# Kernel optimization log

Hardware: AMD Instinct MI355X
Metric: run time of the kernel (lower is better)

The kernel has to match this reference:

```python
"""Hybrid interleaved decoder trunk: 4 layers cycling three causal token mixers.

Layer i uses mixer (i mod 3): 0 = multi-head latent attention (low-rank q / kv
compression, decoupled rotary key), 1 = DSA-style sparse attention (lightweight
ReLU indexer, per-query top-k, gathered keys), 2 = sliding-window GQA (window 128)
with learned per-head attention sinks, computed in banded 128-query blocks.
Every layer is a single pre-RMSNorm sub-layer: ONE combined input projection
produces the mixer's streams, 4 memory cross-attention query heads and a SiLU
gate path of the full branch width (self heads ++ memory heads); the
concatenated head outputs are multiplied by SiLU(gate) and passed through ONE
output projection, then added to the residual. A single T5 relative-position
bias table (32 log-spaced buckets x 32 heads) is shared by all layers and added
to the logits of the DSA and sliding-window mixers. A final RMSNorm is applied.

Inputs:  x (BATCH, SEQ, D_MODEL), mem (BATCH, 256, D_MODEL), parameters.
Output:  (BATCH, SEQ, D_MODEL).
"""
import math
import jax, jax.numpy as jnp
from jax import lax
import numpy as np

D_MODEL = 2048
BATCH = 8
SEQ = 2048
DEPTH = 4

N_MIXERS = 3
EPS = 1e-6
BLOCK = 128
NEG_INF = -1e30

N_BUCKETS = 32
MAX_DISTANCE = 128
N_BIAS_HEADS = 32

MEM_LEN = 256
MEM_HEADS = 4
MEM_HEAD_DIM = 256
MEM_WIDTH = MEM_HEADS * MEM_HEAD_DIM

SELF_WIDTH = D_MODEL
BRANCH_WIDTH = SELF_WIDTH + MEM_WIDTH

A_HEADS = 16
A_Q_LORA = 1536
A_KV_LORA = 512
A_NOPE = 128
A_ROPE = 64
A_V = 128
ROPE_THETA = 10000.0
A_IN = A_Q_LORA + A_KV_LORA + A_ROPE + MEM_WIDTH + BRANCH_WIDTH

B_HEADS = N_BIAS_HEADS
B_KV_HEADS = 4
B_HEAD_DIM = 64
IDX_HEADS = 16
IDX_DIM = 64
IDX_TOPK_MAX = 256
B_IN = (B_HEADS * B_HEAD_DIM + 2 * B_KV_HEADS * B_HEAD_DIM + IDX_HEADS * IDX_DIM
        + IDX_DIM + IDX_HEADS + MEM_WIDTH + BRANCH_WIDTH)

C_HEADS = N_BIAS_HEADS
C_KV_HEADS = 4
C_HEAD_DIM = 64
WINDOW = 128
C_IN = C_HEADS * C_HEAD_DIM + 2 * C_KV_HEADS * C_HEAD_DIM + MEM_WIDTH + BRANCH_WIDTH

N_A = (DEPTH + 2) // 3
N_B = (DEPTH + 1) // 3
N_C = DEPTH // 3


def _rmsnorm(x, g):
    xf = x.astype(jnp.float32)
    y = xf * lax.rsqrt(jnp.mean(xf * xf, axis=-1, keepdims=True) + EPS)
    return (y * g.astype(jnp.float32)).astype(x.dtype)


def _split(h, sizes):
    offs = [int(v) for v in np.cumsum(sizes)[:-1]]
    return jnp.split(h, offs, axis=-1)


def _rope(x):
    S, d = x.shape[1], x.shape[-1]
    inv = 1.0 / (ROPE_THETA ** (jnp.arange(0, d, 2, dtype=jnp.float32) / d))
    ang = jnp.arange(S, dtype=jnp.float32)[:, None] * inv[None, :]
    if x.ndim == 4:
        ang = ang[:, None, :]
    cos, sin = jnp.cos(ang), jnp.sin(ang)
    xf = x.astype(jnp.float32)
    x1, x2 = xf[..., : d // 2], xf[..., d // 2:]
    return jnp.concatenate([x1 * cos - x2 * sin, x2 * cos + x1 * sin], axis=-1).astype(x.dtype)


def _t5_bucket(rel):
    n = jnp.maximum(rel, 0)
    max_exact = N_BUCKETS // 2
    nf = jnp.maximum(n, 1).astype(jnp.float32)
    large = max_exact + (jnp.log(nf / max_exact) / math.log(MAX_DISTANCE / max_exact)
                         * (N_BUCKETS - max_exact)).astype(jnp.int32)
    large = jnp.minimum(large, N_BUCKETS - 1)
    return jnp.where(n < max_exact, n, large)


def _to_blocks(t):
    B, S = t.shape[0], t.shape[1]
    return t.reshape((B, S // BLOCK, BLOCK) + t.shape[2:]).swapaxes(0, 1)


def _from_blocks(o):
    nb, B = o.shape[0], o.shape[1]
    return o.swapaxes(0, 1).reshape((B, nb * BLOCK) + o.shape[3:])


def _mla_branch(h, w_in, q_norm, w_uq, kv_norm, w_ukv):
    B, S, _ = h.shape
    nb = S // BLOCK
    c_q, c_kv, k_rope, mq, gate = _split(h @ w_in, [A_Q_LORA, A_KV_LORA, A_ROPE, MEM_WIDTH, BRANCH_WIDTH])
    q = (_rmsnorm(c_q, q_norm) @ w_uq).reshape(B, S, A_HEADS, A_NOPE + A_ROPE)
    kv = (_rmsnorm(c_kv, kv_norm) @ w_ukv).reshape(B, S, A_HEADS, A_NOPE + A_V)
    q_nope, q_rope = q[..., :A_NOPE], _rope(q[..., A_NOPE:])
    k_nope, v = kv[..., :A_NOPE], kv[..., A_NOPE:]
    k_rope = _rope(k_rope)
    scale = (A_NOPE + A_ROPE) ** -0.5
    key_idx = jnp.arange(S)

    def block(args):
        qn, qr, start = args
        s = (jnp.einsum('bqhd,bkhd->bhqk', qn, k_nope, preferred_element_type=jnp.float32)
             + jnp.einsum('bqhd,bkd->bhqk', qr, k_rope, preferred_element_type=jnp.float32)) * scale
        causal = (start + jnp.arange(BLOCK))[:, None] >= key_idx[None, :]
        p = jax.nn.softmax(jnp.where(causal, s, NEG_INF), axis=-1)
        return jnp.einsum('bhqk,bkhd->bqhd', p.astype(v.dtype), v)

    o = lax.map(block, (_to_blocks(q_nope), _to_blocks(q_rope), jnp.arange(nb) * BLOCK))
    return _from_blocks(o).reshape(B, S, A_HEADS * A_V), mq, gate


def _dsa_branch(h, w_in, rel_bias):
    B, S, _ = h.shape
    nb = S // BLOCK
    k_top = min(IDX_TOPK_MAX, S // 4)
    G = B_HEADS // B_KV_HEADS
    q, k, v, iq, ik, iw, mq, gate = _split(h @ w_in, [
        B_HEADS * B_HEAD_DIM, B_KV_HEADS * B_HEAD_DIM, B_KV_HEADS * B_HEAD_DIM,
        IDX_HEADS * IDX_DIM, IDX_DIM, IDX_HEADS, MEM_WIDTH, BRANCH_WIDTH])
    q = q.reshape(B, S, B_KV_HEADS, G, B_HEAD_DIM)
    k = k.reshape(B, S, B_KV_HEADS, B_HEAD_DIM)
    v = v.reshape(B, S, B_KV_HEADS, B_HEAD_DIM)
    iq = iq.reshape(B, S, IDX_HEADS, IDX_DIM)
    key_idx = jnp.arange(S)
    gather = jax.vmap(lambda t, i: t[i])

    def block(args):
        qb, iqb, iwb, start = args
        qi = start + jnp.arange(BLOCK)
        dots = jnp.einsum('bqhd,bkd->bqhk', iqb, ik, preferred_element_type=jnp.float32) * IDX_DIM ** -0.5
        score = jnp.einsum('bqhk,bqh->bqk', jax.nn.relu(dots), iwb.astype(jnp.float32)) * IDX_HEADS ** -0.5
        score = jnp.where(qi[:, None] >= key_idx[None, :], score, NEG_INF)
        _, sel = lax.top_k(score, k_top)
        kg = gather(k, sel)
        vg = gather(v, sel)
        rel = qi[None, :, None] - sel
        bias = rel_bias[_t5_bucket(rel)].astype(jnp.float32)
        bias = bias.reshape(B, BLOCK, k_top, B_KV_HEADS, G).transpose(0, 1, 3, 4, 2)
        s = jnp.einsum('bqgjd,bqkgd->bqgjk', qb, kg, preferred_element_type=jnp.float32) * B_HEAD_DIM ** -0.5 + bias
        s = jnp.where((rel >= 0)[:, :, None, None, :], s, NEG_INF)
        p = jax.nn.softmax(s, axis=-1)
        return jnp.einsum('bqgjk,bqkgd->bqgjd', p.astype(vg.dtype), vg)

    o = lax.map(block, (_to_blocks(q), _to_blocks(iq), _to_blocks(iw), jnp.arange(nb) * BLOCK))
    return _from_blocks(o).reshape(B, S, B_HEADS * B_HEAD_DIM), mq, gate


def _swa_branch(h, w_in, sinks, rel_bias):
    B, S, _ = h.shape
    nb = S // BLOCK
    G = C_HEADS // C_KV_HEADS
    q, k, v, mq, gate = _split(h @ w_in, [
        C_HEADS * C_HEAD_DIM, C_KV_HEADS * C_HEAD_DIM, C_KV_HEADS * C_HEAD_DIM, MEM_WIDTH, BRANCH_WIDTH])
    q = q.reshape(B, S, C_KV_HEADS, G, C_HEAD_DIM)

    def band(t):
        tb = t.reshape(B, nb, BLOCK, C_KV_HEADS, C_HEAD_DIM)
        prev = jnp.concatenate([jnp.zeros_like(tb[:, :1]), tb[:, :-1]], axis=1)
        return jnp.concatenate([prev, tb], axis=2).swapaxes(0, 1)

    qi = jnp.arange(BLOCK)
    kj = jnp.arange(2 * BLOCK)
    rel = qi[:, None] + BLOCK - kj[None, :]
    in_window = (rel >= 0) & (rel < WINDOW)
    bias = rel_bias[_t5_bucket(rel)].astype(jnp.float32)
    bias = bias.reshape(BLOCK, 2 * BLOCK, C_KV_HEADS, G).transpose(2, 3, 0, 1)
    sink = sinks.astype(jnp.float32).reshape(C_KV_HEADS, G)[None, :, :, None, None]
    scale = C_HEAD_DIM ** -0.5

    def block(args):
        qb, kb, vb, start = args
        valid = in_window & ((start - BLOCK + kj) >= 0)[None, :]
        s = jnp.einsum('bqgjd,bkgd->bgjqk', qb, kb, preferred_element_type=jnp.float32) * scale + bias
        s = jnp.where(valid, s, NEG_INF)
        m = jnp.maximum(jnp.max(s, axis=-1, keepdims=True), sink)
        e = jnp.exp(s - m)
        p = e / (jnp.sum(e, axis=-1, keepdims=True) + jnp.exp(sink - m))
        return jnp.einsum('bgjqk,bkgd->bqgjd', p.astype(vb.dtype), vb)

    o = lax.map(block, (_to_blocks(q), band(k), band(v), jnp.arange(nb) * BLOCK))
    return _from_blocks(o).reshape(B, S, C_HEADS * C_HEAD_DIM), mq, gate


def _memory_attention(mq, mem_kv):
    B, S, _ = mq.shape
    mk, mv = jnp.split(mem_kv, 2, axis=-1)
    mq = mq.reshape(B, S, MEM_HEADS, MEM_HEAD_DIM)
    mk = mk.reshape(B, -1, MEM_HEADS, MEM_HEAD_DIM)
    mv = mv.reshape(B, -1, MEM_HEADS, MEM_HEAD_DIM)
    s = jnp.einsum('bqhd,bkhd->bhqk', mq, mk, preferred_element_type=jnp.float32) * MEM_HEAD_DIM ** -0.5
    p = jax.nn.softmax(s, axis=-1)
    return jnp.einsum('bhqk,bkhd->bqhd', p.astype(mv.dtype), mv).reshape(B, S, MEM_WIDTH)


def setup_inputs(seed: int = 0) -> dict:
    key = jax.random.key(seed)
    ks = jax.random.split(key, 16)
    nrm = jax.random.normal
    f32 = jnp.float32
    return {
        "x": nrm(ks[0], (BATCH, SEQ, D_MODEL), f32),
        "mem": nrm(ks[1], (BATCH, MEM_LEN, D_MODEL), f32),
        "norm_in": 1.0 + 0.02 * nrm(ks[2], (DEPTH, D_MODEL), f32),
        "final_norm": 1.0 + 0.02 * nrm(ks[3], (D_MODEL,), f32),
        "mem_norm": 1.0 + 0.02 * nrm(ks[4], (D_MODEL,), f32),
        "rel_bias": 0.2 * nrm(ks[5], (N_BUCKETS, N_BIAS_HEADS), f32),
        "w_in_a": nrm(ks[6], (N_A, D_MODEL, A_IN), f32) * D_MODEL ** -0.5,
        "a_q_norm": 1.0 + 0.02 * nrm(ks[7], (N_A, A_Q_LORA), f32),
        "w_uq": nrm(ks[8], (N_A, A_Q_LORA, A_HEADS * (A_NOPE + A_ROPE)), f32) * A_Q_LORA ** -0.5,
        "a_kv_norm": 1.0 + 0.02 * nrm(ks[9], (N_A, A_KV_LORA), f32),
        "w_ukv": nrm(ks[10], (N_A, A_KV_LORA, A_HEADS * (A_NOPE + A_V)), f32) * A_KV_LORA ** -0.5,
        "w_in_b": nrm(ks[11], (N_B, D_MODEL, B_IN), f32) * D_MODEL ** -0.5,
        "w_in_c": nrm(ks[12], (N_C, D_MODEL, C_IN), f32) * D_MODEL ** -0.5,
        "c_sinks": nrm(ks[13], (N_C, C_HEADS), f32),
        "w_mem_kv": nrm(ks[14], (DEPTH, D_MODEL, 2 * MEM_WIDTH), f32) * D_MODEL ** -0.5,
        "w_out": nrm(ks[15], (DEPTH, BRANCH_WIDTH, D_MODEL), f32) * BRANCH_WIDTH ** -0.5,
    }


def reference(x, mem, norm_in, final_norm, mem_norm, rel_bias, w_in_a, a_q_norm, w_uq,
              a_kv_norm, w_ukv, w_in_b, w_in_c, c_sinks, w_mem_kv, w_out):
    mem_n = _rmsnorm(mem, mem_norm)
    for i in range(DEPTH):
        h = _rmsnorm(x, norm_in[i])
        kind, j = i % N_MIXERS, i // N_MIXERS
        if kind == 0:
            self_out, mq, gate = _mla_branch(h, w_in_a[j], a_q_norm[j], w_uq[j], a_kv_norm[j], w_ukv[j])
        elif kind == 1:
            self_out, mq, gate = _dsa_branch(h, w_in_b[j], rel_bias)
        else:
            self_out, mq, gate = _swa_branch(h, w_in_c[j], c_sinks[j], rel_bias)
        mem_out = _memory_attention(mq, mem_n @ w_mem_kv[i])
        y = jnp.concatenate([self_out, mem_out], axis=-1) * jax.nn.silu(gate)
        x = x + y @ w_out[i]
    return _rmsnorm(x, final_norm)
```

## Files before the change

### kernel.hip

```cpp
#include <hip/hip_runtime.h>
#include <hip/hip_cooperative_groups.h>
#include <stdint.h>
namespace cg = cooperative_groups;

typedef unsigned short u16;
typedef __attribute__((ext_vector_type(8))) short bf16x8;
typedef __attribute__((ext_vector_type(4))) short s16x4;
typedef __attribute__((ext_vector_type(16))) float f32x16;
typedef __attribute__((ext_vector_type(4))) float f32x4;
typedef __attribute__((ext_vector_type(2))) float f32x2;
typedef __attribute__((ext_vector_type(4))) unsigned u32x4;
typedef __attribute__((ext_vector_type(2))) unsigned u32x2;
typedef __attribute__((ext_vector_type(2))) __bf16 bf16x2_t;
typedef short v4i16_t __attribute__((ext_vector_type(4)));
#define DI __device__ __forceinline__
#define MFMA(a, b, c) __builtin_amdgcn_mfma_f32_32x32x16_bf16((a), (b), (c), 0, 0, 0)

constexpr int SEQ = 2048, NTOK = 16384;
constexpr int LDS_LUT = 133120, LDS_ITEM = LDS_LUT + 32 * 528, LDS_BYTES = LDS_ITEM + 64;
constexpr float LOG2E = 1.4426950408889634f;
constexpr float NEGV = -1e30f;
constexpr float Y_SCALE = 16.f, WOUT_SCALE = 256.f, CQ_SCALE = 16.f, WUQ_SCALE = 256.f, H_SCALE = 16.f, WIN_SCALE = 256.f;

constexpr size_t OFF_Y = 0;
// ... 360 lines not shown
DI void run_gemm(const u16* A, int lda, const u16* Bt, int M, int N, int K, const Epi& e, char* smem, int nA = 0, int uA = 0, int uB = 0) {
  __syncthreads();
  pg8::Gemm g{A, Bt, M, N, K, lda};
  pg8::StaticOrder S; S.init(M, N, gridDim.x, blockIdx.x);
  if (nA > 0 && (int)gridDim.x > nA && nA * uA + ((int)gridDim.x - nA) * uB == S.nwg) { S.nA = nA; S.uA = uA; S.uB = uB; }
  pg8::gemm_phase<FP8>(( __attribute__((address_space(3))) unsigned char*)smem, g, S, e);
  __syncthreads();
}

typedef __attribute__((address_space(3))) unsigned* lds_u32p;
template <int OFF> DI void rd4(bf16x8 (&f)[4], unsigned addr) {
  asm volatile("ds_read_b128 %0, %4 offset:%5\n\tds_read_b128 %1, %4 offset:%6\n\tds_read_b128 %2, %4 offset:%7\n\tds_read_b128 %3, %4 offset:%8\n\ts_waitcnt lgkmcnt(0)"
               : "=&v"(f[0]), "=&v"(f[1]), "=&v"(f[2]), "=&v"(f[3]) : "v"(addr), "i"(OFF), "i"(OFF + 32), "i"(OFF + 64), "i"(OFF + 96) : "memory");
}
template <int OFF> DI void rdv8(s16x4 (&v)[8], unsigned addr) {
  asm volatile("ds_read_b64_tr_b16 %0, %8 offset:%9\n\tds_read_b64_tr_b16 %1, %8 offset:%10\n\tds_read_b64_tr_b16 %2, %8 offset:%11\n\tds_read_b64_tr_b16 %3, %8 offset:%12\n\t"
               "ds_read_b64_tr_b16 %4, %8 offset:%13\n\tds_read_b64_tr_b16 %5, %8 offset:%14\n\tds_read_b64_tr_b16 %6, %8 offset:%15\n\tds_read_b64_tr_b16 %7, %8 offset:%16\n\ts_waitcnt lgkmcnt(0)"
               : "=&v"(v[0]), "=&v"(v[1]), "=&v"(v[2]), "=&v"(v[3]), "=&v"(v[4]), "=&v"(v[5]), "=&v"(v[6]), "=&v"(v[7])
               : "v"(addr), "i"(OFF), "i"(OFF + 512), "i"(OFF + 1024), "i"(OFF + 1536), "i"(OFF + 2048), "i"(OFF + 2560), "i"(OFF + 3072), "i"(OFF + 3584) : "memory");
}
template <int KSTR, int ND, int N>
DI f32x16 s_block(unsigned kaddr, const bf16x8* qf) {
  const f32x16 z16 = {0.f, 0.f, 0.f, 0.f, 0.f, 0.f, 0.f, 0.f, 0.f, 0.f, 0.f, 0.f, 0.f, 0.f, 0.f, 0.f};
  bf16x8 f[4];
  rd4<N * 32 * KSTR>(f, kaddr);
  f32x16 a = MFMA(f[0], qf[0], z16); a = MFMA(f[1], qf[1], a); a = MFMA(f[2], qf[2], a); a = MFMA(f[3], qf[3], a);
  if constexpr (ND > 4) { rd4<N * 32 * KSTR + 128>(f, kaddr); a = MFMA(f[0], qf[4], a); a = MFMA(f[1], qf[5], a); a = MFMA(f[2], qf[6], a); a = MFMA(f[3], qf[7], a); }
  if constexpr (ND > 8) { rd4<N * 32 * KSTR + 256>(f, kaddr); a = MFMA(f[0], qf[8], a); a = MFMA(f[1], qf[9], a); a = MFMA(f[2], qf[10], a); a = MFMA(f[3], qf[11], a); }
  if constexpr (ND > 12) { rd4<N * 32 * KSTR + 384>(f, kaddr); a = MFMA(f[0], qf[12], a); a = MFMA(f[1], qf[13], a); a = MFMA(f[2], qf[14], a); a = MFMA(f[3], qf[15], a); }
  return a;
}
template <int CB> DI void pv_block(f32x16& o, unsigned vaddr, const bf16x8 (&pb)[2][2]) {
  s16x4 v[8];
  rdv8<CB * 4096>(v, vaddr);
#pragma unroll
  for (int q = 0; q < 4; ++q) {
    const bf16x8 vf = {v[2 * q][0], v[2 * q][1], v[2 * q][2], v[2 * q][3], v[2 * q + 1][0], v[2 * q + 1][1], v[2 * q + 1][2], v[2 * q + 1][3]};
    o = MFMA(vf, pb[q >> 1][q & 1], o);
  }
}
template <int DQK, int W1, int DV, int VW, int MODE>
DI void attn_core(const u16* __restrict__ k1, int ldk1, const u16* __restrict__ k2, int ldk2, const u16* __restrict__ vsrc, int ldv,
                  int kv_len, int kbase0, int ntiles, const u16* qrow, int tq, int tq0, float c2, int vcb0, u16* yrow,
                  const u16* grow, const unsigned* maskrow, const float* lutw, float bias_far, float m_init, float l_init, char* smem) {
  constexpr int KSTR = DQK * 2 + 16, KCH = DQK / 8;
  constexpr int ND = DQK / 16, NCB = DV / 32, BUF = 64 * KSTR + (VW / 32) * 4096;
  constexpr int NKI = KSTR / 16, NVI = VW / 8;
  static_assert(ND % 4 == 0 && NCB <= 4, "fragment batches");
  int tid0 = threadIdx.x; asm volatile("" : "+v"(tid0));
  const int lane = tid0 & 63, r32 = lane & 31, hi = lane >> 5;
  const int wv = __builtin_amdgcn_readfirstlane(tid0 >> 6);
  const unsigned lds0 = (unsigned)(uintptr_t)smem;
  bf16x8 qf[ND];
#pragma unroll
  for (int d0 = 0; d0 < ND; ++d0) qf[d0] = *(const bf16x8*)(qrow + d0 * 16 + hi * 8);
  f32x16 o[NCB];
#pragma unroll
  for (int cb = 0; cb < NCB; ++cb)
#pragma unroll
    for (int r = 0; r < 16; ++r) o[cb][r] = 0.f;
  float m = m_init, l = (hi == 0) ? l_init : 0.f;
  const unsigned klane = (unsigned)(r32 * KSTR + hi * 16);
  const unsigned vlane = (unsigned)(64 * KSTR + vcb0 * 4096 + ((lane >> 4) & 1) * 32 + (lane & 3) * 8 + (4 * hi + ((lane & 15) >> 2)) * 64);
  unsigned mwn[2] = {0u, 0u};
  constexpr int NKS = (NKI + 7) / 8, NVS = (NVI + 7) / 8;
  const u16* kptr[NKS]; int kstr[NKS]; const u16* vptr[NVS];
  if (MODE != 2) {
    int ln = threadIdx.x & 63; asm volatile("" : "+v"(ln));
#pragma unroll
    for (int ii = 0; ii < NKS; ++ii) {
      const int i = wv + 8 * ii, ob = i * 1024 + ln * 16, row = ob / KSTR;
      int c = (ob - row * KSTR) >> 4; c = (c >= KCH) ? 0 : c;
      const bool seg1 = c < W1 / 8;
      kptr[ii] = seg1 ? (k1 + ((kbase0 + row) * ldk1 + c * 8)) : (k2 + ((kbase0 + row) * ldk2 + (c - W1 / 8) * 8));
      kstr[ii] = seg1 ? 64 * ldk1 : 64 * ldk2;
    }
#pragma unroll
    for (int ii = 0; ii < NVS; ++ii) {
      const int i = wv + 8 * ii, ob = i * 1024 + ln * 16, cbk = ob >> 12, row = (ob & 4095) >> 6, cw = (ob & 63) >> 4;
      vptr[ii] = vsrc + ((kbase0 + row) * ldv + (cbk * 4 + cw) * 8);
    }
  }
  auto stage_tile = [&](int kb, int buf) {
    const unsigned bofs = (unsigned)(buf * BUF);
    if (MODE != 2) {
#pragma unroll
      for (int ii = 0; ii < NKS; ++ii) {
        const int i = wv + 8 * ii;
        if (i < NKI) { __builtin_amdgcn_global_load_lds((const unsigned*)kptr[ii], (lds_u32p)(smem + bofs + i * 1024), 16, 0, 0); kptr[ii] += kstr[ii]; }
      }
#pragma unroll
      for (int ii = 0; ii < NVS; ++ii) {
        const int i = wv + 8 * ii;
        if (i < NVI) { __builtin_amdgcn_global_load_lds((const unsigned*)vptr[ii], (lds_u32p)(smem + bofs + 64 * KSTR + i * 1024), 16, 0, 0); vptr[ii] += 64 * ldv; }
      }
    } else {
      int ln = threadIdx.x & 63; asm volatile("" : "+v"(ln));
#pragma unroll
      for (int ii = 0; ii < NKS; ++ii) {
        const int i = wv + 8 * ii;
        if (i < NKI) {
          const int ob = i * 1024 + ln * 16, row = ob / KSTR;
          int c = (ob - row * KSTR) >> 4; c = (c >= KCH) ? 0 : c;
          int key = kb + row; key = key < 0 ? 0 : (key >= kv_len ? kv_len - 1 : key);
          const u16* src = (c < W1 / 8) ? (k1 + (key * ldk1 + c * 8)) : (k2 + (key * ldk2 + (c - W1 / 8) * 8));
          __builtin_amdgcn_global_load_lds((const unsigned*)src, (lds_u32p)(smem + bofs + i * 1024), 16, 0, 0);
        }
      }
#pragma unroll
      for (int ii = 0; ii < NVS; ++ii) {
        const int i = wv + 8 * ii;
        if (i < NVI) {
          const int ob = i * 1024 + ln * 16, cbk = ob >> 12, row = (ob & 4095) >> 6, cw = (ob & 63) >> 4;
          int key = kb + row; key = key < 0 ? 0 : (key >= kv_len ? kv_len - 1 : key);
          __builtin_amdgcn_global_load_lds((const unsigned*)(vsrc + (key * ldv + (cbk * 4 + cw) * 8)), (lds_u32p)(smem + bofs + 64 * KSTR + i * 1024), 16, 0, 0);
        }
      }
    }
    if (MODE == 1) { mwn[0] = maskrow[(kb >> 5)]; mwn[1] = maskrow[(kb >> 5) + 1]; }
  };
  stage_tile(kbase0, 0);
  asm volatile("s_waitcnt vmcnt(0)" ::: "memory");
  __syncthreads();
  for (int t = 0; t < ntiles; ++t) {
    const int kb = kbase0 + t * 64;
    const unsigned bufa = lds0 + (unsigned)((t & 1) * BUF);
    const unsigned mw0 = mwn[0], mw1 = mwn[1];
    if (t + 1 < ntiles) stage_tile(kb + 64, (t + 1) & 1);
    if (!(MODE == 0 && kb > tq0 + 31)) {
      f32x16 s[2];
      s[0] = s_block<KSTR, ND, 0>(bufa + klane, qf);
      s[1] = s_block<KSTR, ND, 1>(bufa + klane, qf);
      if (MODE == 0) {
        s[0] = s[0] * c2; s[1] = s[1] * c2;
        if (__builtin_amdgcn_readfirstlane((int)(kb + 63 > tq0))) {
#pragma unroll
          for (int n = 0; n < 2; ++n)
#pragma unroll
            for (int i = 0; i < 16; ++i) { const int key = kb + 32 * n + crow(i, hi); if (key > tq) s[n][i] = NEGV; }
        }
      } else if (MODE == 1) {
        const bool far = (tq0 - (kb + 63)) >= 128;
#pragma unroll
        for (int n = 0; n < 2; ++n) {
          const unsigned wb = (n ? mw1 : mw0) >> (4 * hi);
          if (far) {
#pragma unroll
            for (int i = 0; i < 16; ++i) {
              const float v = fmaf(s[n][i], c2, bias_far);
              s[n][i] = ((wb >> ((i & 3) + 8 * (i >> 2))) & 1u) ? v : NEGV;
            }
          } else {
#pragma unroll
            for (int i = 0; i < 16; ++i) {
              const int key = kb + 32 * n + crow(i, hi);
              int rel = tq - key; rel = rel < 0 ? 0 : (rel > 128 ? 128 : rel);
              const float v = fmaf(s[n][i], c2, lutw[rel]);
              s[n][i] = ((wb >> ((i & 3) + 8 * (i >> 2))) & 1u) ? v : NEGV;
            }
          }
        }
      } else if (MODE == 2) {
#pragma unroll
        for (int n = 0; n < 2; ++n)
#pragma unroll
          for (int i = 0; i < 16; ++i) {
            const int key = kb + 32 * n + crow(i, hi), rel = tq - key;
            const bool ok = ((unsigned)rel < 128u) && (key >= 0);
            const float v = fmaf(s[n][i], c2, lutw[rel & 127]);
            s[n][i] = ok ? v : NEGV;
          }
      } else {
#pragma unroll
        for (int n = 0; n < 2; ++n)
#pragma unroll
          for (int i = 0; i < 16; ++i) s[n][i] *= c2;
      }
      float mx = s[0][0];
#pragma unroll
      for (int i = 1; i < 16; ++i) mx = fmaxf(mx, s[0][i]);
#pragma unroll
      for (int i = 0; i < 16; ++i) mx = fmaxf(mx, s[1][i]);
      mx = xhalf_max(mx);
      if (__any(mx - m > 8.0f)) {
        const float mnew = fmaxf(m, mx), alpha = __builtin_amdgcn_exp2f(m - mnew);
        m = mnew; l *= alpha;
#pragma unroll
        for (int cb = 0; cb < NCB; ++cb)
#pragma unroll
          for (int r = 0; r < 16; ++r) o[cb][r] *= alpha;
      }
      {
        const float nm = -m;
        f32x16 e0 = s[0] + nm, e1 = s[1] + nm;
#pragma unroll
        for (int i = 0; i < 16; ++i) { e0[i] = __builtin_amdgcn_exp2f(e0[i]); e1[i] = __builtin_amdgcn_exp2f(e1[i]); }
        s[0] = e0; s[1] = e1;
        const f32x16 sm = e0 + e1;
        typedef __attribute__((ext_vector_type(8))) float f32x8;
        const f32x8 h8 = sm.lo + sm.hi;
        const f32x4 h4 = h8.lo + h8.hi;
        const f32x2 h2 = h4.lo + h4.hi;
        l += h2[0] + h2[1];
      }
      bf16x8 pb[2][2];
#pragma unroll
      for (int n = 0; n < 2; ++n)
#pragma unroll
        for (int s2 = 0; s2 < 2; ++s2) {
          u32x4 pw = {pk2(s[n][8 * s2 + 0], s[n][8 * s2 + 1]), pk2(s[n][8 * s2 + 2], s[n][8 * s2 + 3]),
                      pk2(s[n][8 * s2 + 4], s[n][8 * s2 + 5]), pk2(s[n][8 * s2 + 6], s[n][8 * s2 + 7])};
          pb[n][s2] = __builtin_bit_cast(bf16x8, pw);
        }
      pv_block<0>(o[0], bufa + vlane, pb);
      if constexpr (NCB > 1) pv_block<1>(o[1], bufa + vlane, pb);
      if constexpr (NCB > 2) pv_block<2>(o[2], bufa + vlane, pb);
      if constexpr (NCB > 3) pv_block<3>(o[3], bufa + vlane, pb);
    }
    asm volatile("s_waitcnt vmcnt(0)" ::: "memory");
    __syncthreads();
  }
  const float inv = __builtin_amdgcn_rcpf(xhalf_sum(l));
#pragma unroll
  for (int cb = 0; cb < NCB; ++cb)
#pragma unroll
    for (int g = 0; g < 4; ++g) {
      const int dv = 32 * cb + 8 * g + 4 * hi;
      const u32x2 gg = *(const u32x2*)(grow + dv);
      float gv[4] = {bf2f(gg[0] & 0xffffu), bf2f(gg[0] >> 16), bf2f(gg[1] & 0xffffu), bf2f(gg[1] >> 16)};
      float ov[4];
#pragma unroll
      for (int j = 0; j < 4; ++j) {
        const float sg = gv[j] * __builtin_amdgcn_rcpf(1.f + __builtin_amdgcn_exp2f(-LOG2E * gv[j]));
        ov[j] = o[cb][4 * g + j] * inv * sg;
      }
      *(unsigned*)((unsigned char*)yrow + dv) = pk4_fp8(ov[0] * Y_SCALE, ov[1] * Y_SCALE, ov[2] * Y_SCALE, ov[3] * Y_SCALE);
      __builtin_amdgcn_sched_barrier(0);
    }
}

DI unsigned ordkey(float f) { const unsigned b = __float_as_uint(f); return b ^ ((unsigned)((int)b >> 31) | 0x80000000u); }
DI void indexer_phase(const u16* __restrict__ P, unsigned* __restrict__ mask) {
  int tidx = threadIdx.x; asm volatile("" : "+v"(tidx));
  const int lane = tidx & 63, r32 = lane & 31, hi = lane >> 5;
  const int gw = blockIdx.x * 8 + (tidx >> 6), nw = gridDim.x * 8;
  for (int base = 0, pass = 0; base < 8192; base += nw, ++pass) {
    const int item = (pass & 1) ? base + (nw - 1 - gw) : base + gw;
    if (item >= 8192) continue;
    const int b = item & 7, t0 = (1023 - (item >> 3)) * 2;
    const size_t brow = (size_t)b * SEQ;
    const int g = (r32 >> 2) & 1, head = 4 * (r32 >> 3) + (r32 & 3);
    bf16x8 aq[4];
#pragma unroll
    for (int s = 0; s < 4; ++s) aq[s] = *(const bf16x8*)(P + (brow + t0 + g) * 7808 + 2560 + head * 64 + 16 * s + 8 * hi);
    float wv[16];
    {
      const u32x4 w0 = *(const u32x4*)(P + (brow + t0 + hi) * 7808 + 3648), w1 = *(const u32x4*)(P + (brow + t0 + hi) * 7808 + 3656);
#pragma unroll
      for (int j = 0; j < 4; ++j) { wv[2 * j] = bf2f(w0[j] & 0xffffu); wv[2 * j + 1] = bf2f(w0[j] >> 16); wv[8 + 2 * j] = bf2f(w1[j] & 0xffffu); wv[8 + 2 * j + 1] = bf2f(w1[j] >> 16); }
    }
    const int tme = t0 + hi, kbmax = (t0 + 1) >> 5;
    unsigned sc[64];
#pragma unroll
    for (int kb = 0; kb < 64; ++kb) {
      unsigned u = 0u;
      if (kb <= kbmax) {
        f32x16 a;
#pragma unroll
        for (int r = 0; r < 16; ++r) a[r] = 0.f;
        const u16* kp = P + (brow + 32 * kb + r32) * 7808 + 3584 + 8 * hi;
#pragma unroll
        for (int s = 0; s < 4; ++s) { const bf16x8 bk = *(const bf16x8*)(kp + 16 * s); a = MFMA(aq[s], bk, a); }
        float v = 0.f;
#pragma unroll
        for (int i = 0; i < 16; ++i) v = fmaf(wv[i], fmaxf(a[i], 0.f), v);
        u = (32 * kb + r32 <= tme) ? ordkey(v) : 0u;
      }
      sc[kb] = u;
    }
    const int target = (tme + 1 < 256) ? tme + 1 : 256;
    unsigned T = 0u;
    for (int bit = 31; bit >= 0; --bit) {
      const unsigned Tp = T | (1u << bit);
      int cnt = 0;
#pragma unroll
      for (int kb = 0; kb < 64; ++kb) cnt += (sc[kb] >= Tp) ? 1 : 0;
#pragma unroll
      for (int o = 16; o; o >>= 1) cnt += __shfl_xor(cnt, o);
      if (cnt >= target) T = Tp;
    }
    unsigned w0 = 0u, w1 = 0u;
#pragma unroll
    for (int kb = 0; kb < 64; ++kb) {
      const bool pred = (sc[kb] >= T) && (sc[kb] != 0u);
      const unsigned long long bal = __ballot(pred);
      const unsigned wd = (unsigned)(bal >> (32 * hi));
      if ((kb & 31) == r32) { if (kb < 32) w0 = wd; else w1 = wd; }
    }
    mask[(brow + tme) * 64 + r32] = w0;
    mask[(brow + tme) * 64 + 32 + r32] = w1;
  }
}

DI void gbar(unsigned* cnt, unsigned target) {
  asm volatile("s_waitcnt vmcnt(0)" ::: "memory");
  __syncthreads();
  if (threadIdx.x == 0) {
    __builtin_amdgcn_fence(__ATOMIC_RELEASE, "agent");
    asm volatile("s_waitcnt vmcnt(0)" ::: "memory");
    __hip_atomic_fetch_add(cnt, 1u, __ATOMIC_RELAXED, __HIP_MEMORY_SCOPE_AGENT);
    while (__hip_atomic_load(cnt, __ATOMIC_RELAXED, __HIP_MEMORY_SCOPE_AGENT) < target) __builtin_amdgcn_s_sleep(1);
    __builtin_amdgcn_fence(__ATOMIC_ACQUIRE, "agent");
    asm volatile("s_waitcnt vmcnt(0)" ::: "memory");
  }
  __syncthreads();
}
#define GSYNC() do { ++bar_gen; gbar(BAR, bar_gen * gridDim.x); } while (0)
__global__ void __launch_bounds__(512, 2) mega(Params p) {
  cg::grid_group grid = cg::this_grid();
  extern __shared__ __attribute__((aligned(16))) char smem[];
  volatile int* s_item = (volatile int*)(smem + LDS_ITEM);
  char* ws = p.ws;
  unsigned char* Y8 = (unsigned char*)(ws + OFF_Y);
  u16* WIN8 = (u16*)(ws + OFF_WIN + 19922944);
  unsigned char* CQ8 = (unsigned char*)(ws + OFF_Y + 67108864);     u16* H = (u16*)(ws + OFF_H); u16* Cb = (u16*)(ws + OFF_Y); u16* Qb = (u16*)(ws + OFF_H);
  u16* KV = (u16*)(ws + OFF_KV); u16* MG = (u16*)(ws + OFF_MG); u16* KR = (u16*)(ws + OFF_KR); u16* Pb = (u16*)(ws + OFF_P);
  u16* WIN = (u16*)(ws + OFF_WIN); u16* WUQ = (u16*)(ws + OFF_WUQ); u16* WUKV = (u16*)(ws + OFF_WUKV); u16* WOUT = (u16*)(ws + OFF_WOUT);
  u16* WMEMALL = (u16*)(ws + OFF_KV); u16* MEMN = (u16*)(ws + OFF_MEMN); u16* MEMKV = (u16*)(ws + OFF_MEMKV);
  unsigned* MASK = (unsigned*)(ws + OFF_MASK); f32x2* ROPE = (f32x2*)(ws + OFF_ROPE); float* LUT = (float*)(ws + OFF_LUT);
  int* CTR = (int*)(ws + OFF_CTR);
  unsigned* BAR = (unsigned*)(ws + OFF_CTR) + 64;
  unsigned bar_gen = 0;
  const int tid = threadIdx.x, lane = tid & 63, wv = __builtin_amdgcn_readfirstlane(tid >> 6), r32 = lane & 31, hi = lane >> 5;
  const int gtid = blockIdx.x * 512 + tid, gthreads = gridDim.x * 512;

  for (int i = gtid; i < 2048 * 32; i += gthreads) {
    const int pos = i >> 5, j = i & 31;
    const float inv = 1.0f / powf(10000.0f, (float)(2 * j) / 64.0f);
    const float ang = (float)pos * inv;
    const float k = rintf(ang * 0.15915494309189535f);
    float r = fmaf(-k, 6.28318548202514648f, ang);
    r = fmaf(-k, -1.74845553e-7f, r);
    f32x2 cs = {__cosf(r), __sinf(r)};
    ROPE[i] = cs;
  }
  for (int i = gtid; i < 129 * 32; i += gthreads) {
    const int rel = i >> 5, h = i & 31;
    int bucket;
    if (rel < 16) bucket = rel;
    else { const int lg = 16 + (int)(logf((float)rel / 16.0f) / 2.0794415416798357f * 16.0f); bucket = lg < 31 ? lg : 31; }
    LUT[i] = p.rel_bias[bucket * 32 + h] * LOG2E;
  }
  rmsnorm_rows<false>(p.mem, p.mem_norm, MEMN, 2048);
#pragma unroll 1
  for (int l = 0; l < 4; ++l) convert_wt<0>(p.w_mem_kv + (size_t)l * 2048 * 2048, 2048, 2048, 2048, WMEMALL + (size_t)l * 2048 * 2048, smem);

  auto convert_layer = [&](int L) {
    const int kind = L % 3, j = L / 3;
    if (kind == 0) {
    convert_wt<1>(p.w_in_a + (size_t)j * 2048 * 6208, 2048, 6208, 3840, WIN, smem, 1.f, 3648, 576, 1536, 2560, 512);
    convert_wt<0, true>(p.w_in_a + (size_t)j * 2048 * 6208, 2048, 6208, 2560, WIN8, smem, WIN_SCALE, 2560, 1536, 0, 576);
    convert_wt<2, true>(p.w_uq + (size_t)j * 1536 * 3072, 1536, 3072, 3072, WUQ, smem, WUQ_SCALE);
    convert_wt<0>(p.w_ukv + (size_t)j * 512 * 4096, 512, 4096, 4096, WUKV, smem);
  } else if (kind == 1) {
    convert_wt<0>(p.w_in_b, 2048, 7760, 4864, WIN, smem, 1.f, 4688, 1616, 2048, 3072);
    convert_wt<0, true>(p.w_in_b, 2048, 7760, 3072, WIN8, smem, WIN_SCALE, 3072, 2048, 0, 1616);
  } else {
    convert_wt<0>(p.w_in_c, 2048, 6656, 3584, WIN, smem, 1.f, 3584, 512, 2048, 3072);
    convert_wt<0, true>(p.w_in_c, 2048, 6656, 3072, WIN8, smem, WIN_SCALE, 3072, 2048, 0, 512);
  }
  };
#pragma unroll 1
  for (int layer = 0; layer < 4; ++layer) {
    const int kind = layer % 3, j = layer / 3;
    const float* xin = (layer == 0) ? p.x : p.out;
    unsigned char* H8 = (unsigned char*)(ws + ((kind == 0) ? OFF_KV + 67108864 : OFF_Y));
    rmsnorm_rows<false>(xin, p.norm_in + layer * 2048, H, NTOK, H8);
    if (layer == 0) convert_layer(0);
    if (layer == 0) { __builtin_amdgcn_fence(__ATOMIC_RELEASE, "agent"); grid.sync(); __builtin_amdgcn_fence(__ATOMIC_ACQUIRE, "agent"); asm volatile("s_waitcnt vmcnt(0)" ::: "memory"); }
    else GSYNC();

    if (kind == 0) {
      { EpiBf<1> e{Cb, 2048, 3648, MG, KR, ROPE, 1.f, 576, 1536, 2560}; run_gemm(H, 2048, WIN, NTOK, 3840, 2048, e, smem); }
      { EpiBf<3> e{Cb, 2048, 2560, MG, nullptr, nullptr, 1.f / (H_SCALE * WIN_SCALE), 1536, 0, 576}; run_gemm<true>((const u16*)H8, 1024, WIN8, NTOK, 2560, 1024, e, smem, 192, 2, 4); }
    }
    else if (kind == 1) {
      { EpiBf<0> e{Pb, 7808, 4688, nullptr, nullptr, nullptr, 1.f, 1616, 2048, 3072}; run_gemm(H, 2048, WIN, NTOK, 4864, 2048, e, smem); }
      { EpiBf<0> e{Pb, 7808, 3072, nullptr, nullptr, nullptr, 1.f / (H_SCALE * WIN_SCALE), 2048, 0, 1616}; run_gemm<true>((const u16*)H8, 1024, WIN8, NTOK, 3072, 1024, e, smem); }
    } else {
      { EpiBf<0> e{Pb, 6656, 3584, nullptr, nullptr, nullptr, 1.f, 512, 2048, 3072}; run_gemm(H, 2048, WIN, NTOK, 3584, 2048, e, smem); }
      { EpiBf<0> e{Pb, 6656, 3072, nullptr, nullptr, nullptr, 1.f / (H_SCALE * WIN_SCALE), 2048, 0, 512}; run_gemm<true>((const u16*)H8, 1024, WIN8, NTOK, 3072, 1024, e, smem, 128, 2, 4); }
    }
    if (layer == 0) { EpiBf<0> e{MEMKV, 8192, 8192, nullptr, nullptr, nullptr}; run_gemm(MEMN, 2048, WMEMALL, 2048, 8192, 2048, e, smem); }
    GSYNC();

    if (kind == 0) {
      anorm_phase(Cb, p.a_q_norm + j * 1536, p.a_kv_norm + j * 512, CQ8);
      GSYNC();
      { EpiBf<2> e{Qb, 3072, 3072, nullptr, nullptr, ROPE, 1.f / (CQ_SCALE * WUQ_SCALE)}; run_gemm<true>((const u16*)CQ8, 768, WUQ, NTOK, 3072, 768, e, smem); }
      { EpiBf<0> e{KV, 4096, 4096, nullptr, nullptr, nullptr}; run_gemm(Cb + 1536, 2048, WUKV, NTOK, 4096, 512, e, smem); }
      GSYNC();
    } else if (kind == 1) {
      indexer_phase(Pb, MASK);
      GSYNC();
    }

    {
      const int nself = (kind == 0) ? 1024 : 2048, total = nself + 512;
      const u16* mgb = (kind == 0) ? MG : Pb;
      const int ldmg = (kind == 0) ? 4096 : (kind == 1 ? 7808 : 6656);
      const int mqcol = (kind == 0) ? 0 : (kind == 1 ? 3664 : 2560);
      const int gatecol = (kind == 0) ? 1024 : (kind == 1 ? 4688 : 3584);
      const u16* memkv = MEMKV + layer * 2048;
      float* lut_all = (float*)(smem + LDS_LUT);
      if (kind != 0) {
        for (int i = tid; i < 32 * 129; i += 512) { const int h = i / 129, r = i - h * 129; lut_all[h * 132 + r] = LUT[r * 32 + h]; }
      }
      if (tid == 0) s_item[0] = atomicAdd(&CTR[layer], 1);
      __syncthreads();
      for (int par = 0;; par ^= 1) {
        const int item = __builtin_amdgcn_readfirstlane(s_item[par]);
        if (item >= total) break;
        if (tid == 0) s_item[par ^ 1] = atomicAdd(&CTR[layer], 1);
        if (item < nself) {
          if (kind == 0) {
            const int qblk = 7 - item / 128, rem = item % 128, b = rem / 16, head = rem % 16;
            const size_t brow = (size_t)b * SEQ;
            const int tq0 = qblk * 256 + 32 * wv, tq = tq0 + r32;
            attn_core<192, 128, 128, 128, 0>(KV + brow * 4096 + head * 256, 4096, KR + brow * 64, 64, KV + brow * 4096 + head * 256 + 128, 4096,
                                            SEQ, 0, 4 * qblk + 4, Qb + (brow + tq) * 3072 + head * 192, tq, tq0, 0.07216878364870322f * LOG2E, 0,
                                            (u16*)(Y8 + (brow + tq) * 3072 + head * 128), mgb + (brow + tq) * ldmg + gatecol + head * 128,
                                            nullptr, nullptr, 0.f, -1e29f, 0.f, smem);
          } else {
            const int qb = 63 - item / 32, rem = item % 32, b = rem / 4, kvh = rem % 4;
            const size_t brow = (size_t)b * SEQ;
            const int head = kvh * 8 + wv, tq0 = qb * 32, tq = tq0 + r32;
            const float* lutw = lut_all + head * 132;
            if (kind == 1) {
              attn_core<64, 64, 64, 64, 1>(Pb + brow * 7808 + 2048 + kvh * 64, 7808, nullptr, 0, Pb + brow * 7808 + 2304 + kvh * 64, 7808,
                                          SEQ, 0, (tq0 + 31) / 64 + 1, Pb + (brow + tq) * 7808 + head * 64, tq, tq0, 0.125f * LOG2E, 0,
                                          (u16*)(Y8 + (brow + tq) * 3072 + head * 64), Pb + (brow + tq) * 7808 + gatecol + head * 64,
                                          MASK + (brow + tq) * 64, lutw, lutw[128], -1e29f, 0.f, smem);
            } else {
              const float sink = p.c_sinks[j * 32 + head] * LOG2E;
              attn_core<64, 64, 64, 64, 2>(Pb + brow * 6656 + 2048 + kvh * 64, 6656, nullptr, 0, Pb + brow * 6656 + 2304 + kvh * 64, 6656,
                                          SEQ, tq0 - 128, 3, Pb + (brow + tq) * 6656 + head * 64, tq, tq0, 0.125f * LOG2E, 0,
                                          (u16*)(Y8 + (brow + tq) * 3072 + head * 64), Pb + (brow + tq) * 6656 + gatecol + head * 64,
                                          nullptr, lutw, 0.f, sink, 1.f, smem);
            }
          }
        } else {
          const int it = item - nself, b = it / 64, mh = (it % 64) / 16, qb = it % 16;
          const size_t brow = (size_t)b * SEQ;
          const int tq0 = qb * 128 + 32 * (wv >> 1), tq = tq0 + r32, vh = wv & 1;
          attn_core<256, 256, 128, 256, 3>(memkv + (size_t)b * 256 * 8192 + mh * 256, 8192, nullptr, 0, memkv + (size_t)b * 256 * 8192 + 1024 + mh * 256, 8192,
                                          256, 0, 4, mgb + (brow + tq) * ldmg + mqcol + mh * 256, tq, tq0, 0.0625f * LOG2E, 4 * vh,
                                          (u16*)(Y8 + (brow + tq) * 3072 + 2048 + mh * 256 + 128 * vh), mgb + (brow + tq) * ldmg + gatecol + 2048 + mh * 256 + 128 * vh,
                                          nullptr, nullptr, 0.f, -1e29f, 0.f, smem);
        }
      }
    }
    convert_wt<0, true>(p.w_out + (size_t)layer * 3072 * 2048, 3072, 2048, 2048, WOUT, smem, WOUT_SCALE);
    if (layer + 1 < 4) convert_layer(layer + 1);
    GSYNC();

    { EpiResid e{xin, p.out, 1.f / (Y_SCALE * WOUT_SCALE)}; run_gemm<true>((const u16*)Y8, 1536, WOUT, NTOK, 2048, 1536, e, smem); }
    GSYNC();
  }
  rmsnorm_rows<true>(p.out, p.final_norm, p.out, NTOK);
}

extern "C" void kernel_launch(void* const* d_in, const int* in_sizes, int n_in, void* d_out, int out_size,
                              void* d_ws, size_t ws_size, hipStream_t stream) {
  static int grid_blocks = 0;
  if (!grid_blocks) {
    int dev = 0, cus = 0, per_cu = 0;
    (void)hipGetDevice(&dev);
    (void)hipDeviceGetAttribute(&cus, hipDeviceAttributeMultiprocessorCount, dev);
    (void)hipFuncSetAttribute((const void*)mega, hipFuncAttributeMaxDynamicSharedMemorySize, LDS_BYTES);
    (void)hipOccupancyMaxActiveBlocksPerMultiprocessor(&per_cu, mega, 512, LDS_BYTES);
    if (per_cu > 1) per_cu = 1;
    grid_blocks = cus * per_cu;
  }
  Params p{};
  p.x = (const float*)d_in[0]; p.mem = (const float*)d_in[1]; p.norm_in = (const float*)d_in[2]; p.final_norm = (const float*)d_in[3];
  p.mem_norm = (const float*)d_in[4]; p.rel_bias = (const float*)d_in[5]; p.w_in_a = (const float*)d_in[6]; p.a_q_norm = (const float*)d_in[7];
  p.w_uq = (const float*)d_in[8]; p.a_kv_norm = (const float*)d_in[9]; p.w_ukv = (const float*)d_in[10]; p.w_in_b = (const float*)d_in[11];
  p.w_in_c = (const float*)d_in[12]; p.c_sinks = (const float*)d_in[13]; p.w_mem_kv = (const float*)d_in[14]; p.w_out = (const float*)d_in[15];
  p.out = (float*)d_out; p.ws = (char*)d_ws;
  (void)hipMemsetAsync((char*)d_ws + OFF_CTR, 0, 1024, stream);
  void* args[] = {&p};
  (void)hipLaunchCooperativeKernel((void*)mega, dim3(grid_blocks), dim3(512), args, LDS_BYTES, stream);
}
```

Baseline: 4.654 ms.

## Replace flat grid barrier with hierarchical per-XCD two-level barrier

```diff
diff --git a/kernel.hip b/kernel.hip
--- a/kernel.hip
+++ b/kernel.hip
@@ -686,20 +686,61 @@
   }
 }
 
-DI void gbar(unsigned* cnt, unsigned target) {
+#define XB_TMO      128
+#define XB_XCNT(j)  (256  + 64 * (j))
+#define XB_XSUB(j)  (1280 + 64 * (j))
+#define XB_XGEN(j)  (2304 + 64 * (j))
+#define XB_TOP      3328
+#define XB_TOPGEN   3392
+#define XCD_BAR_WORDS 3456
+#define XB_SPIN_CAP (1u << 22)
+DI unsigned xb_ld(unsigned* p)              { return __hip_atomic_load(p, __ATOMIC_RELAXED, __HIP_MEMORY_SCOPE_AGENT); }
+DI unsigned xb_add(unsigned* p, unsigned v) { return __hip_atomic_fetch_add(p, v, __ATOMIC_RELAXED, __HIP_MEMORY_SCOPE_AGENT); }
+DI unsigned xb_xcc_id() { return (unsigned)__builtin_amdgcn_s_getreg((3 << 11) | 20) & 0xFu; }
+#define XB_SPIN(cond, bar) do { unsigned _sp = 0; while (cond) { __builtin_amdgcn_s_sleep(1); \
+    if ((++_sp & 255u) == 0u) { if (xb_ld(&(bar)[XB_TMO])) break; if (_sp > XB_SPIN_CAP) { atomicAdd(&(bar)[XB_TMO], 1u); break; } } } } while (0)
+DI void xcd_barrier_complete(unsigned* bar, unsigned x, unsigned& nloc, unsigned& nx) {
+  const unsigned G = gridDim.x;
+  unsigned sum, cnt, mine, sp = 0u;
+  for (;;) {
+    sum = 0u; cnt = 0u; mine = 0u;
+#pragma unroll
+    for (unsigned j = 0; j < 16; ++j) { const unsigned c = xb_ld(&bar[XB_XCNT(j)]); sum += c; cnt += (c > 0u) ? 1u : 0u; mine = (j == x) ? c : mine; }
+    if (sum == G) break;
+    __builtin_amdgcn_s_sleep(1);
+    if ((++sp & 255u) == 0u) { if (xb_ld(&bar[XB_TMO])) break; if (sp > XB_SPIN_CAP) { atomicAdd(&bar[XB_TMO], 1u); break; } }
+  }
+  nloc = mine > 0u ? mine : 1u; nx = cnt > 0u ? cnt : 1u;
+}
+DI void xcd_barrier(unsigned* bar, volatile unsigned* st) {
   asm volatile("s_waitcnt vmcnt(0)" ::: "memory");
   __syncthreads();
   if (threadIdx.x == 0) {
-    __builtin_amdgcn_fence(__ATOMIC_RELEASE, "agent");
-    asm volatile("s_waitcnt vmcnt(0)" ::: "memory");
-    __hip_atomic_fetch_add(cnt, 1u, __ATOMIC_RELAXED, __HIP_MEMORY_SCOPE_AGENT);
-    while (__hip_atomic_load(cnt, __ATOMIC_RELAXED, __HIP_MEMORY_SCOPE_AGENT) < target) __builtin_amdgcn_s_sleep(1);
-    __builtin_amdgcn_fence(__ATOMIC_ACQUIRE, "agent");
-    asm volatile("s_waitcnt vmcnt(0)" ::: "memory");
+    const unsigned x = xb_xcc_id();
+    __builtin_amdgcn_s_waitcnt(0);
+    unsigned nloc = st[0], nx = st[1];
+    if (nloc == 0u) { xcd_barrier_complete(bar, x, nloc, nx); st[0] = nloc; st[1] = nx; }
+    const unsigned old = xb_add(&bar[XB_XSUB(x)], 1u);
+    const unsigned gen = old / nloc;
+    if (old + 1u == (gen + 1u) * nloc) {
+      __builtin_amdgcn_fence(__ATOMIC_RELEASE, "agent");
+      asm volatile("s_waitcnt vmcnt(0)" ::: "memory");
+      const unsigned og = xb_add(&bar[XB_TOP], 1u);
+      const unsigned tg = og / nx;
+      if (og + 1u == (tg + 1u) * nx) xb_add(&bar[XB_TOPGEN], 1u);
+      else XB_SPIN(xb_ld(&bar[XB_TOPGEN]) == tg, bar);
+      __builtin_amdgcn_fence(__ATOMIC_ACQUIRE, "agent");
+      xb_add(&bar[XB_XGEN(x)], 1u);
+      asm volatile("s_waitcnt vmcnt(0)" ::: "memory");
+    } else {
+      XB_SPIN(xb_ld(&bar[XB_XGEN(x)]) == gen, bar);
+      __builtin_amdgcn_fence(__ATOMIC_ACQUIRE, "agent");
+      asm volatile("s_waitcnt vmcnt(0)" ::: "memory");
+    }
   }
   __syncthreads();
 }
-#define GSYNC() do { ++bar_gen; gbar(BAR, bar_gen * gridDim.x); } while (0)
+#define GSYNC() xcd_barrier(XBAR, xb_st)
 __global__ void __launch_bounds__(512, 2) mega(Params p) {
   cg::grid_group grid = cg::this_grid();
   extern __shared__ __attribute__((aligned(16))) char smem[];
@@ -713,8 +754,10 @@
   u16* WMEMALL = (u16*)(ws + OFF_KV); u16* MEMN = (u16*)(ws + OFF_MEMN); u16* MEMKV = (u16*)(ws + OFF_MEMKV);
   unsigned* MASK = (unsigned*)(ws + OFF_MASK); f32x2* ROPE = (f32x2*)(ws + OFF_ROPE); float* LUT = (float*)(ws + OFF_LUT);
   int* CTR = (int*)(ws + OFF_CTR);
-  unsigned* BAR = (unsigned*)(ws + OFF_CTR) + 64;
-  unsigned bar_gen = 0;
+  unsigned* XBAR = (unsigned*)(ws + OFF_CTR + 1024);
+  volatile unsigned* xb_st = (volatile unsigned*)(smem + LDS_ITEM + 16);
+  if (threadIdx.x == 0) { xb_st[0] = 0u; xb_st[1] = 0u; (void)xb_add(&XBAR[XB_XCNT(xb_xcc_id())], 1u); }
+  __syncthreads();
   const int tid = threadIdx.x, lane = tid & 63, wv = __builtin_amdgcn_readfirstlane(tid >> 6), r32 = lane & 31, hi = lane >> 5;
   const int gtid = blockIdx.x * 512 + tid, gthreads = gridDim.x * 512;
 
@@ -872,7 +915,7 @@
   p.w_uq = (const float*)d_in[8]; p.a_kv_norm = (const float*)d_in[9]; p.w_ukv = (const float*)d_in[10]; p.w_in_b = (const float*)d_in[11];
   p.w_in_c = (const float*)d_in[12]; p.c_sinks = (const float*)d_in[13]; p.w_mem_kv = (const float*)d_in[14]; p.w_out = (const float*)d_in[15];
   p.out = (float*)d_out; p.ws = (char*)d_ws;
-  (void)hipMemsetAsync((char*)d_ws + OFF_CTR, 0, 1024, stream);
+  (void)hipMemsetAsync((char*)d_ws + OFF_CTR, 0, 16384, stream);
   void* args[] = {&p};
   (void)hipLaunchCooperativeKernel((void*)mega, dim3(grid_blocks), dim3(512), args, LDS_BYTES, stream);
 }
```

New measurement: 4.423 ms. 1.05x faster.
